# Kernel optimization log

Hardware: AMD Instinct MI355X
Metric: run time of the kernel (lower is better)

The kernel has to match this reference:

```python
import jax, jax.numpy as jnp
from jax import lax
import numpy as np

D_MODEL = 2048
BATCH = 16
SEQ = 256
DEPTH = 4
DEC_BATCH = 8
DEC_SEQ = 1024

GRID_W = 64
N_AB = (DEPTH + 1) // 2
N_POOL = DEPTH // 2
C_A = D_MODEL // 2
HEAD_A = 64
H_A = C_A // HEAD_A
DECAY_LORA = 64
ICLR_LORA = 64
GATE_LORA = 160
C_B = D_MODEL // 2
HEAD_B = 128
H_B = C_B // HEAD_B
CONV_W = 3
CHUNK = 64
C_PA = 3 * C_A + 2 * DECAY_LORA + 2 * ICLR_LORA + GATE_LORA
C_PB = 4 * C_B + 4 * H_B
C_IN = C_PA + C_PB
POOL_WINDOWS = (2, 4, 8, 16)
N_POOL_GROUPS = 4
C_G = D_MODEL // N_POOL_GROUPS
D_FF = ((8 * D_MODEL + 3 * 256 - 1) // (3 * 256)) * 256
RMS_EPS = 1e-6
GN_EPS = 64e-5


def _rmsnorm(x, w):
    xf = x.astype(jnp.float32)
    y = xf * lax.rsqrt(jnp.mean(xf * xf, -1, keepdims=True) + RMS_EPS)
    return (y * w.astype(jnp.float32)).astype(x.dtype)


def _l2norm(x, eps):
    return x * lax.rsqrt(jnp.sum(x * x, -1, keepdims=True) + eps)


def _from_prev(x, axis):
    pad = [(0, 0)] * x.ndim
    pad[axis] = (1, 0)
    return lax.slice_in_dim(jnp.pad(x, pad), 0, x.shape[axis], axis=axis)


def _from_next(x, axis):
    pad = [(0, 0)] * x.ndim
    pad[axis] = (0, 1)
    return lax.slice_in_dim(jnp.pad(x, pad), 1, x.shape[axis] + 1, axis=axis)


def _token_shift(p, grid):
    b, t, ch = p.shape
    if grid:
        rows = t // GRID_W
        p4 = p.reshape(b, rows, GRID_W, ch // 4, 4)
        s = jnp.stack([_from_prev(p4[..., 0], 2), _from_next(p4[..., 1], 2),
                       _from_prev(p4[..., 2], 1), _from_next(p4[..., 3], 1)], -1)
    else:
        p2 = p.reshape(b, t, ch // 2, 2)
        s = jnp.stack([_from_prev(p2[..., 0], 1), _from_next(p2[..., 1], 1)], -1)
    return s.reshape(b, t, ch)


def _centred_dwconv(x, w):
    t = x.shape[1]
    half = CONV_W // 2
    xp = jnp.pad(x, ((0, 0), (half, CONV_W - 1 - half), (0, 0)))
    return sum(xp[:, j:j + t] * w[j] for j in range(CONV_W))


def _groupnorm_heads(y, w, b):
    mu = jnp.mean(y, -1, keepdims=True)
    var = jnp.mean(jnp.square(y - mu), -1, keepdims=True)
    return (y - mu) * lax.rsqrt(var + GN_EPS) * w + b


def _rwkv7_scan(r, w, k, v, a, bb, s0, reverse):
    def step(S, inp):
        r_t, w_t, k_t, v_t, a_t, b_t = inp
        sa = jnp.einsum('bhvk,bhk->bhv', S, a_t)
        S = S * w_t[:, :, None, :] + sa[..., None] * b_t[:, :, None, :] + v_t[..., None] * k_t[:, :, None, :]
        return S, jnp.einsum('bhvk,bhk->bhv', S, r_t)
    xs = tuple(jnp.moveaxis(z, 1, 0) for z in (r, w, k, v, a, bb))
    S, ys = lax.scan(step, s0, xs, reverse=reverse)
    return jnp.moveaxis(ys, 0, 1), S


def _gdn_chunked(q, k, v, g, beta, s0):
    bn, t, h, dk = q.shape
    dv = v.shape[-1]
    n = t // CHUNK

    def blk(z):
        return jnp.moveaxis(z.reshape(bn, n, CHUNK, *z.shape[2:]), 3, 2)
    q = blk(q) * (dk ** -0.5)
    k = blk(k)
    v = blk(v)
    beta = blk(beta)
    g = jnp.cumsum(blk(g), axis=-1)
    idx = jnp.arange(CHUNK)
    incl = idx[:, None] >= idx[None, :]
    strict = idx[:, None] > idx[None, :]
    decay = jnp.exp(jnp.where(incl, g[..., :, None] - g[..., None, :], -jnp.inf))
    kb = k * beta[..., None]
    lmat = jnp.einsum('bnhik,bnhjk->bnhij', kb, k) * decay * strict
    amat = lmat + jnp.eye(CHUNK, dtype=lmat.dtype)
    rhs = jnp.concatenate([v * beta[..., None], kb * jnp.exp(g)[..., None]], -1)
    sol = lax.linalg.triangular_solve(amat, rhs, left_side=True, lower=True, unit_diagonal=True)
    u, wy = sol[..., :dv], sol[..., dv:]
    attn = jnp.einsum('bnhik,bnhjk->bnhij', q, k) * decay
    qg = q * jnp.exp(g)[..., None]
    g_last = g[..., -1]
    k_dec = k * jnp.exp(g_last[..., None] - g)[..., None]

    def step(S, inp):
        qg_c, w_c, u_c, attn_c, kd_c, gl_c = inp
        v_new = u_c - jnp.einsum('bhck,bhkv->bhcv', w_c, S)
        o = jnp.einsum('bhck,bhkv->bhcv', qg_c, S) + jnp.einsum('bhij,bhjv->bhiv', attn_c, v_new)
        S = S * jnp.exp(gl_c)[..., None, None] + jnp.einsum('bhck,bhcv->bhkv', kd_c, v_new)
        return S, o
    xs = tuple(jnp.moveaxis(z, 1, 0) for z in (qg, wy, u, attn, k_dec, g_last))
    S, o = lax.scan(step, s0, xs)
    o = jnp.transpose(o, (1, 0, 3, 2, 4)).reshape(bn, t, h, dv)
    return o, S


def _mixer_ab(h, grid, s_rwkv0, s_delta0, w_in, w_out, mu, w0, w2, a0, a2, g2, k_k, k_a, r_k,
              ln_w, ln_b, conv_w, a_log, dt_bias, gn_w):
    f32 = jnp.float32
    b, t, _ = h.shape
    p = h @ w_in
    pa = p[..., :C_PA]
    pa = (pa + (_token_shift(pa, grid) - pa) * mu).astype(f32)
    r, k, v, w_lo, a_lo, g_lo = jnp.split(
        pa, [C_A, 2 * C_A, 3 * C_A, 3 * C_A + 2 * DECAY_LORA, 3 * C_A + 2 * DECAY_LORA + 2 * ICLR_LORA], -1)
    w_lo = jnp.tanh(w_lo.reshape(b, t, 2, DECAY_LORA))
    a_lo = a_lo.reshape(b, t, 2, ICLR_LORA)
    w_log = -jax.nn.softplus(-(w0 + jnp.einsum('btdr,drc->btdc', w_lo, w2))) - 0.5
    decay = jnp.exp(-jnp.exp(w_log))
    iclr = jax.nn.sigmoid(a0 + jnp.einsum('btdr,drc->btdc', a_lo, a2))
    gate = jax.nn.sigmoid(g_lo) @ g2

    def heads(z):
        return z.reshape(b, t, H_A, HEAD_A)
    kk = _l2norm(heads(k * k_k), 1e-12)
    rh, vh = heads(r), heads(v)
    lnw, lnb = ln_w.reshape(H_A, HEAD_A), ln_b.reshape(H_A, HEAD_A)
    ys, fin_a = [], []
    for d in range(2):
        k_d = heads(k * (1 + (iclr[:, :, d] - 1) * k_a))
        y_d, s_d = _rwkv7_scan(rh, heads(decay[:, :, d]), k_d, vh, -kk, kk * heads(iclr[:, :, d]),
                               s_rwkv0[:, d].astype(f32), d == 1)
        ys.append(_groupnorm_heads(y_d, lnw, lnb) + jnp.sum(rh * k_d * r_k, -1, keepdims=True) * vh)
        fin_a.append(s_d)
    o_a = (ys[0] + ys[1]).reshape(b, t, C_A) * gate
    pb = p[..., C_PA:]
    qkv = jax.nn.silu(_centred_dwconv(pb[..., :3 * C_B], conv_w)).astype(f32)
    qd, kd, vd = jnp.split(qkv, 3, -1)
    qd = _l2norm(qd.reshape(b, t, H_B, HEAD_B), 1e-6)
    kd = _l2norm(kd.reshape(b, t, H_B, HEAD_B), 1e-6)
    vd = vd.reshape(b, t, H_B, HEAD_B)
    z = pb[..., 3 * C_B:4 * C_B].astype(f32).reshape(b, t, H_B, HEAD_B)
    beta = jax.nn.sigmoid(pb[..., 4 * C_B:4 * C_B + 2 * H_B].astype(f32)).reshape(b, t, 2, H_B)
    alpha = pb[..., 4 * C_B + 2 * H_B:].astype(f32).reshape(b, t, 2, H_B)
    g_log = -jnp.exp(a_log) * jax.nn.softplus(alpha + dt_bias)
    o_f, s_f = _gdn_chunked(qd, kd, vd, g_log[:, :, 0], beta[:, :, 0], s_delta0[:, 0].astype(f32))
    fl = lambda u_: jnp.flip(u_, 1)
    o_r, s_r = _gdn_chunked(fl(qd), fl(kd), fl(vd), fl(g_log[:, :, 1]), fl(beta[:, :, 1]),
                            s_delta0[:, 1].astype(f32))
    o_bd = o_f + fl(o_r)
    o_bd = o_bd * lax.rsqrt(jnp.mean(o_bd * o_bd, -1, keepdims=True) + RMS_EPS) * gn_w * jax.nn.silu(z)
    o_b = o_bd.reshape(b, t, C_B)
    out = jnp.concatenate([o_a, o_b], -1).astype(h.dtype) @ w_out
    return out, jnp.stack(fin_a, 1).astype(h.dtype), jnp.stack([s_f, s_r], 1).astype(h.dtype)


def _multiscale_pool(h, w_pool, scale):
    f32 = jnp.float32
    b, t, _ = h.shape
    hf = h.astype(f32)
    cs = jnp.pad(jnp.cumsum(hf, 1), ((0, 0), (1, 0), (0, 0)))
    pos = jnp.arange(t)
    means = []
    for gi, win in enumerate(POOL_WINDOWS):
        lo = jnp.clip(pos - win // 2, 0, t)
        hi = jnp.clip(pos - win // 2 + win, 0, t)
        cg = cs[..., gi * C_G:(gi + 1) * C_G]
        s = jnp.take(cg, hi, axis=1) - jnp.take(cg, lo, axis=1)
        means.append(s / (hi - lo).astype(f32)[:, None])
    p = jnp.stack(means, 2) - hf.reshape(b, t, N_POOL_GROUPS, C_G)
    y = jnp.einsum('btgc,gce->btge', p, w_pool).reshape(b, t, D_MODEL)
    return (y * scale).astype(h.dtype)


def _swiglu(h, wg, wu, wd):
    return (jax.nn.silu(h @ wg) * (h @ wu)) @ wd


def _trunk(x, cond, grid, s_rwkv0, s_delta0, shared, ab, pool, keep_state):
    mod_w, mod_b, norm_mix_w, norm_ffn_w, norm_final_w, w_gate, w_up, w_down = shared
    pool_w, pool_scale = pool
    cond_act = jax.nn.silu(cond)
    st_r, st_d = [], []
    for l in range(DEPTH):
        mod = (cond_act @ mod_w[l] + mod_b[l]).reshape(cond.shape[0], 1, 6, D_MODEL)
        shift_m, scale_m, gate_m, shift_f, scale_f, gate_f = (mod[:, :, j] for j in range(6))
        h = _rmsnorm(x, norm_mix_w[l]) * (1 + scale_m) + shift_m
        i = l // 2
        if l % 2 == 0:
            out, s_r, s_d = _mixer_ab(h, grid, s_rwkv0[:, i], s_delta0[:, i], *(prm[i] for prm in ab))
            if keep_state:
                st_r.append(s_r)
                st_d.append(s_d)
        else:
            out = _multiscale_pool(h, pool_w[i], pool_scale[i])
        x = x + gate_m * out
        h = _rmsnorm(x, norm_ffn_w[l]) * (1 + scale_f) + shift_f
        x = x + gate_f * _swiglu(h, w_gate[l], w_up[l], w_down[l])
    y = _rmsnorm(x, norm_final_w)
    if keep_state:
        return y, jnp.stack(st_r, 1), jnp.stack(st_d, 1)
    return y, None, None


def setup_inputs(seed: int = 0) -> dict:
    key = jax.random.key(seed)
    ks = iter(jax.random.split(key, 48))
    f32 = jnp.float32
    D = D_MODEL

    def nrm(shape, s):
        return jax.random.normal(next(ks), shape, f32) * s

    def uni(shape, lo, hi):
        return jax.random.uniform(next(ks), shape, f32, minval=lo, maxval=hi)

    dt = jnp.exp(uni((N_AB, 2, H_B), float(np.log(1e-3)), float(np.log(1e-1))))
    return {
        'x_prompt': nrm((BATCH, SEQ, D), 1.0),
        'x_sample': nrm((DEC_BATCH, DEC_SEQ, D), 1.0),
        'state_rwkv': nrm((DEC_BATCH, N_AB, 2, H_A, HEAD_A, HEAD_A), 1.0),
        'state_delta': nrm((DEC_BATCH, N_AB, 2, H_B, HEAD_B, HEAD_B), 0.3),
        'c': nrm((DEC_BATCH, D), 1.0),
        'c_ctx': nrm((D,), 1.0),
        'mod_w': nrm((DEPTH, D, 6 * D), 0.5 * D ** -0.5),
# ... rest of the reference not shown
```

## Files before the change

kernel.hip:

```cpp
#include <hip/hip_runtime.h>
#include <cstdio>
#include <cstdint>

namespace pg8 {
#define PG8_LAS __attribute__((address_space(3)))
typedef unsigned short bf16_t;
typedef short bf16x8 __attribute__((ext_vector_type(8)));
typedef float f32x4 __attribute__((ext_vector_type(4)));
typedef unsigned u32x4 __attribute__((ext_vector_type(4)));
constexpr int BM = 256, BK = 64, HALF = 128, HTB = HALF * BK * 2  , STAGE_BYTES = 8 * HTB, NXCD = 8, WGM = 8;

__host__ __device__ __forceinline__ int lds_byte(int r, int c) { const int st = (r >> 4) * 2 + (c >> 5), rr = r & 15, cc = c & 31, ob = rr * 64 + cc * 2; return st * 1024 + (ob ^ (((ob >> 9) & 1) << 5)); }
__host__ __device__ __forceinline__ void stage_rc(int b, int& R, int& C) { const int st = b / 1024, sb = b % 1024, swz = sb ^ (((sb >> 9) & 1) << 5); R = (st >> 1) * 16 + swz / 64; C = (st & 1) * 32 + (swz % 64) / 2; }
__host__ __device__ __forceinline__ int perm32(int rho) { const int n = rho >> 4, i = rho & 15; return 8 * (i >> 2) + 4 * n + (i & 3); }

struct Unit { int pm, pn; };
struct Gemm { const bf16_t* A; const bf16_t* Bt; int M, N, K, lda, ldb, gsh, gk; };

struct StaticOrder {
    int nM, nN, nwg, G, c;
    __host__ __device__ void init(int M, int N, int G_, int c_) { nM = M / BM; nN = N / BM; nwg = nM * nN; G = G_; c = c_; }
    __host__ __device__ bool next(int i, Unit& u) const {
        const long L = (long)i * G + c; if (L >= nwg) return false;
        int wgid = (int)L; { const int q = nwg / NXCD, r = nwg % NXCD, xcd = wgid % NXCD, off = wgid / NXCD; wgid = (xcd < r ? xcd * (q + 1) : r * (q + 1) + (xcd - r) * q) + off; }
// ... 286 lines not shown
            if (og + 1u == (tg + 1u) * nx) xb_add(&bar[XB_TOPGEN], 1u);
            else XB_SPIN(xb_ld(&bar[XB_TOPGEN]) == tg, bar);
            __builtin_amdgcn_fence(__ATOMIC_ACQUIRE, "agent");
            xb_add(&bar[XB_XGEN(b.x)], 1u);
            asm volatile("s_waitcnt vmcnt(0)" ::: "memory");
        } else {
            XB_SPIN(xb_ld(&bar[XB_XGEN(b.x)]) == gen, bar);
            __builtin_amdgcn_fence(__ATOMIC_ACQUIRE, "agent");
            asm volatile("s_waitcnt vmcnt(0)" ::: "memory");
        }
    }
    __syncthreads();
}

enum { I_XP = 0, I_XS, I_SRW, I_SDL, I_C, I_CCTX, I_MODW, I_MODB, I_NMIX, I_NFFN, I_NFIN, I_WIN, I_WOUT, I_MU, I_W0, I_W2, I_A0, I_A2, I_G2, I_KK, I_KA, I_RK, I_LNW, I_LNB,
       I_CONVW, I_ALOG, I_DTB, I_GNW, I_POOLW, I_POOLS, I_WG, I_WU, I_WD, N_IN };
struct Args { const float* in[N_IN]; float* out; unsigned char* ws; int ph_lo, ph_hi; };
constexpr size_t OUT_SRW = (size_t)NTOK * D, OUT_SDL = OUT_SRW + (size_t)16 * 2 * 2 * 16 * 64 * 64;

__device__ __forceinline__ void conv_item(const float* W, int K, int N, bf16* WT, int drow0, LAS float* scr, int kb, int nb, int lane) {
    const int k0 = 64 * kb, n0 = 32 * nb;
#pragma unroll 8
    for (int i = 0; i < 32; ++i) { const int kk = 2 * i + (lane >> 5); scr[kk * 33 + (lane & 31)] = W[(size_t)(k0 + kk) * N + n0 + (lane & 31)]; }
    LDS_WAIT(); asm volatile("" ::: "memory");
    const int c = lane & 7;
#pragma unroll
    for (int j = 0; j < 4; ++j) { const int n = (lane >> 3) + 8 * j; const LAS float* s = scr + (8 * c) * 33 + n;
        v4u o; o.x = pk2(s[0 * 33], s[1 * 33]); o.y = pk2(s[2 * 33], s[3 * 33]); o.z = pk2(s[4 * 33], s[5 * 33]); o.w = pk2(s[6 * 33], s[7 * 33]);
        *(v4u*)(WT + (size_t)(drow0 + n) * K + k0 + 8 * c) = o; }
    LDS_WAIT(); asm volatile("" ::: "memory");
}
__device__ __forceinline__ int win_row(int n) { return n < 3072 ? n : (n < CPA ? PC_LORA + (n - 3072) : (n < CPA + 4096 ? PC_GDN + (n - CPA) : n)); }

__device__ __forceinline__ void ph_pre(const Args& a, LAS unsigned char* lds) {
    const int tid = opaque_tid(), lane = tid & 63, wave = __builtin_amdgcn_readfirstlane(tid >> 6);
    const int G = gridDim.x;
    LAS float* ca = (LAS float*)lds;
    LAS float* red = (LAS float*)(lds + 2048 * 9 * 4);
    for (int i = tid; i < 9 * 2048; i += NTHR) { const int c = i / 2048, k = i - c * 2048; const float v = c == 0 ? a.in[I_CCTX][k] : a.in[I_C][(c - 1) * 2048 + k]; ca[k * 9 + c] = siluf_(v); }
    __syncthreads();
    float* MOD = (float*)(a.ws + WS_MOD);
    for (int task = blockIdx.x; task < 4 * 96; task += G) {
        const int l = task / 96, cb = task - l * 96;
        const float* wp = a.in[I_MODW] + ((size_t)l * 2048 + wave * 256) * 12288 + cb * 128 + lane * 2;
        float acc[9][2];
#pragma unroll
        for (int c = 0; c < 9; ++c) { acc[c][0] = 0.f; acc[c][1] = 0.f; }
        for (int k8 = 0; k8 < 256; k8 += 8) {
            f32x2 wv[8];
#pragma unroll
            for (int j = 0; j < 8; ++j) wv[j] = *(const f32x2*)(wp + (size_t)(k8 + j) * 12288);
#pragma unroll
            for (int j = 0; j < 8; ++j) { const LAS float* cp = ca + (wave * 256 + k8 + j) * 9;
#pragma unroll
                for (int c = 0; c < 9; ++c) { const float s = cp[c]; acc[c][0] += s * wv[j].x; acc[c][1] += s * wv[j].y; } }
        }
#pragma unroll
        for (int c = 0; c < 9; ++c) { red[(wave * 18 + c * 2) * 64 + lane] = acc[c][0]; red[(wave * 18 + c * 2 + 1) * 64 + lane] = acc[c][1]; }
        __syncthreads();
        for (int o = tid; o < 9 * 128; o += NTHR) { const int c = o >> 7, col = o & 127, ln = col >> 1, j = col & 1; float s = a.in[I_MODB][l * 12288 + cb * 128 + col];
#pragma unroll
            for (int w = 0; w < 8; ++w) s += red[(w * 18 + c * 2 + j) * 64 + ln];
            MOD[((size_t)l * 9 + c) * 12288 + cb * 128 + col] = s; }
        __syncthreads();
    }
    __syncthreads();
    LAS float* scr = (LAS float*)(lds + wave * 16384);
    const int gw = blockIdx.x * NWAVES + wave, NGW = G * NWAVES;
    bf16* WIN = (bf16*)(a.ws + WS_WIN); bf16* WOUT = (bf16*)(a.ws + WS_WOUT); bf16* WGU = (bf16*)(a.ws + WS_WGU); bf16* WDN = (bf16*)(a.ws + WS_WDN); bf16* WPOOL = (bf16*)(a.ws + WS_WPOOL);
    constexpr int IT_WIN = 32 * 238, IT_WOUT = 32 * 64, IT_GU = 32 * 176, IT_DN = 88 * 64, IT_POOL = 8 * 16;
    constexpr int NITEMS = 2 * IT_WIN + 2 * IT_WOUT + 8 * IT_GU + 4 * IT_DN + 8 * IT_POOL;
    for (int it = gw; it < NITEMS; it += NGW) {
        int r = it;
        if (r < 2 * IT_WIN) { const int i = r / IT_WIN; r -= i * IT_WIN; const int kb = r / 238, nb = r - kb * 238;
            conv_item(a.in[I_WIN] + (size_t)i * 2048 * 7616, 2048, 7616, WIN + (size_t)i * PW * 2048, win_row(32 * nb), scr, kb, nb, lane); continue; } r -= 2 * IT_WIN;
        if (r < 2 * IT_WOUT) { const int i = r / IT_WOUT; r -= i * IT_WOUT; const int kb = r / 64, nb = r - kb * 64;
            conv_item(a.in[I_WOUT] + (size_t)i * 2048 * 2048, 2048, 2048, WOUT + (size_t)i * 2048 * 2048, 32 * nb, scr, kb, nb, lane); continue; } r -= 2 * IT_WOUT;
        if (r < 8 * IT_GU) { const int li = r / IT_GU; r -= li * IT_GU; const int l = li >> 1, up = li & 1; const int kb = r / 176, nb = r - kb * 176; const int n0 = 32 * nb;
            conv_item(a.in[up ? I_WU : I_WG] + (size_t)l * 2048 * DFF, 2048, DFF, WGU + (size_t)l * 11264 * 2048, (n0 >> 7) * 256 + up * 128 + (n0 & 127), scr, kb, nb, lane); continue; } r -= 8 * IT_GU;
        if (r < 4 * IT_DN) { const int l = r / IT_DN; r -= l * IT_DN; const int kb = r / 64, nb = r - kb * 64;
            conv_item(a.in[I_WD] + (size_t)l * DFF * 2048, DFF, 2048, WDN + (size_t)l * 2048 * DFF, 32 * nb, scr, kb, nb, lane); continue; } r -= 4 * IT_DN;
        { const int ig = r / IT_POOL; r -= ig * IT_POOL; const int kb = r / 16, nb = r - kb * 16;
            conv_item(a.in[I_POOLW] + (size_t)ig * 512 * 512, 512, 512, WPOOL + (size_t)ig * 512 * 512, 32 * nb, scr, kb, nb, lane); }
    }
    { bf16* LW = (bf16*)(a.ws + WS_LORA); const int gt = blockIdx.x * NTHR + tid, NGT = G * NTHR;
        for (int idx = gt; idx < 8 * 65536; idx += NGT) { const int mat = idx >> 16, n = (idx >> 6) & 1023, k = idx & 63;
            const float v = (mat < 4 ? a.in[I_W2] : a.in[I_A2])[((size_t)(mat & 3) * 64 + k) * 1024 + n]; LW[idx] = (bf16)f2bf(v); }
        for (int idx = gt; idx < 2 * 1024 * 160; idx += NGT) { const int i2 = idx / (1024 * 160), r = idx - i2 * 1024 * 160, n = r / 160, k = r - n * 160;
            LW[8 * 65536 + idx] = (bf16)f2bf(a.in[I_G2][((size_t)i2 * 160 + k) * 1024 + n]); } }
    for (int r = gw; r < 128; r += NGW) { bf16* row = WIN + ((size_t)(r >> 6) * PW + 7616 + (r & 63)) * 2048; const v4u z = {0u, 0u, 0u, 0u};
#pragma unroll
        for (int j = 0; j < 4; ++j) *(v4u*)(row + (j * 64 + lane) * 8) = z; }
}

__device__ __forceinline__ void ph_norm(const Args& a, int l, int which) {
    const int tid = opaque_tid(), lane = tid & 63, wave = __builtin_amdgcn_readfirstlane(tid >> 6);
    const int gw = blockIdx.x * NWAVES + wave, NGW = gridDim.x * NWAVES;
    const float* nw = a.in[which ? I_NFFN : I_NMIX] + l * 2048;
    const float* MOD = (const float*)(a.ws + WS_MOD) + (size_t)l * 9 * 12288;
    bf16* H = (bf16*)(a.ws + WS_H);
    const bool from_in = (l == 0 && which == 0);
    for (int m = gw; m < NTOK; m += NGW) {
        const float* xr = from_in ? (m < NPROMPT ? a.in[I_XP] + (size_t)m * D : a.in[I_XS] + (size_t)(m - NPROMPT) * D) : a.out + (size_t)m * D;
        const int cond = m < NPROMPT ? 0 : 1 + ((m - NPROMPT) >> 10);
        const float* sh = MOD + (size_t)cond * 12288 + (which ? 3 : 0) * 2048; const float* sc = sh + 2048;
        f32x4 v[8]; float s = 0.f;
#pragma unroll
        for (int j = 0; j < 8; ++j) { v[j] = *(const f32x4*)(xr + 4 * lane + 256 * j); s += (v[j].x * v[j].x + v[j].y * v[j].y) + (v[j].z * v[j].z + v[j].w * v[j].w); }
        const float rstd = 1.0f / sqrtf(wave_sum(s) * (1.0f / D) + RMS_EPS);
#pragma unroll
        for (int j = 0; j < 8; ++j) { const int c = 4 * lane + 256 * j; const f32x4 w = *(const f32x4*)(nw + c), s1 = *(const f32x4*)(sc + c), s0 = *(const f32x4*)(sh + c);
            const f32x4 y = (v[j] * rstd) * w * (s1 + 1.0f) + s0;
            v2u o; o.x = pk2(y.x, y.y); o.y = pk2(y.z, y.w); *(v2u*)(H + (size_t)m * D + c) = o; }
    }
}
__device__ __forceinline__ void ph_final(const Args& a) {
    const int tid = opaque_tid(), lane = tid & 63, wave = __builtin_amdgcn_readfirstlane(tid >> 6);
// ... 82 lines not shown
#pragma unroll
    for (int p = 0; p < 2; ++p)
#pragma unroll
        for (int j = 0; j < 4; ++j) { const int e0 = 2 * j - 4 * p; const bool on = ((lane >> 2) & 3) == q && (e0 == (lane & 3) || e0 + 1 == (lane & 3)) && (j >> 1) == p;
            sel[p].u[j] = on ? (((lane & 1) == 0) ? 0x00003F80u : 0x3F800000u) : 0u; }
    bool mlt[4], mle[4]; f32x4 eye;
#pragma unroll
    for (int n = 0; n < 4; ++n) { mlt[n] = (4 * q + n) < c; mle[n] = (4 * q + n) <= c; eye[n] = (4 * q + n) == c ? 1.f : 0.f; }
    const int nch = T >> 4;
    const int kof = (3 + d) * 1024, bof = (5 + d) * 1024, lof = (7 + d) * 1024;
    v2u nr[4], na[4], nk[4], nb[4], nlw[4], nv[4];
    { const int tok = d ? T - 1 - c : c; const int mrow = row0 + tok; const bf16* rw = RW + (((size_t)(mrow >> 4) * 16 + h) * 9) * 1024 + (mrow & 15) * 16 + 4 * q;
#pragma unroll
        for (int g = 0; g < 4; ++g) { nr[g] = *(const v2u*)(rw + 256 * g); na[g] = *(const v2u*)(rw + 1024 + 256 * g); nk[g] = *(const v2u*)(rw + kof + 256 * g); nb[g] = *(const v2u*)(rw + bof + 256 * g); nlw[g] = *(const v2u*)(rw + lof + 256 * g); nv[g] = *(const v2u*)(rw + 2048 + 256 * g); } }
    for (int ch = 0; ch < nch; ++ch) {
        Frag f_at[2], f_rt[2], f_bt[2], f_kt[2], f_bh[2], f_kh[2], f_v[2];
#pragma unroll
        for (int g = 0; g < 4; ++g) {
            const int ks = g >> 1, hf = g & 1;
            float lw_[4] = {bflo(nlw[g].x), bfhi(nlw[g].x), bflo(nlw[g].y), bfhi(nlw[g].y)};
            float r_[4] = {bflo(nr[g].x), bfhi(nr[g].x), bflo(nr[g].y), bfhi(nr[g].y)}, a_[4] = {bflo(na[g].x), bfhi(na[g].x), bflo(na[g].y), bfhi(na[g].y)};
            float k_[4] = {bflo(nk[g].x), bfhi(nk[g].x), bflo(nk[g].y), bfhi(nk[g].y)}, b_[4] = {bflo(nb[g].x), bfhi(nb[g].x), bflo(nb[g].y), bfhi(nb[g].y)};
            float at[4], rt[4], bt[4], kt[4], bh[4], kh[4];
#pragma unroll
            for (int n = 0; n < 4; ++n) {
                const float G = row_scan16(lw_[n]); const float E1 = __builtin_amdgcn_exp2f(G), E2 = __builtin_amdgcn_rcpf(E1); const float E3 = DPP_SHR(E1, 1, 1.0f);
                const float ec = lane_get(E1, (lane & 48) | 15); wscr[(g * 4 + n) * 64 + lane] = ec;
                at[n] = a_[n] * E3; rt[n] = r_[n] * E1; bt[n] = b_[n] * E2; kt[n] = k_[n] * E2; bh[n] = bt[n] * ec; kh[n] = kt[n] * ec;
            }
            f_at[ks].u[2 * hf] = cvtpk(at[0], at[1]); f_at[ks].u[2 * hf + 1] = cvtpk(at[2], at[3]); f_rt[ks].u[2 * hf] = cvtpk(rt[0], rt[1]); f_rt[ks].u[2 * hf + 1] = cvtpk(rt[2], rt[3]);
            f_bt[ks].u[2 * hf] = cvtpk(bt[0], bt[1]); f_bt[ks].u[2 * hf + 1] = cvtpk(bt[2], bt[3]); f_kt[ks].u[2 * hf] = cvtpk(kt[0], kt[1]); f_kt[ks].u[2 * hf + 1] = cvtpk(kt[2], kt[3]);
            f_bh[ks].u[2 * hf] = cvtpk(bh[0], bh[1]); f_bh[ks].u[2 * hf + 1] = cvtpk(bh[2], bh[3]); f_kh[ks].u[2 * hf] = cvtpk(kh[0], kh[1]); f_kh[ks].u[2 * hf + 1] = cvtpk(kh[2], kh[3]);
            f_v[ks].u[2 * hf] = nv[g].x; f_v[ks].u[2 * hf + 1] = nv[g].y;
            __builtin_amdgcn_sched_barrier(0);
        }
        LAS v2u* sV = (LAS v2u*)(wscr + 3072); LAS v4u* sBK = (LAS v4u*)(wscr + 1024);
#pragma unroll
        for (int g = 0; g < 4; ++g) { const f32x4 dv = mma(f_v[g >> 1], sel[g & 1], F4Z); sV[g * 64 + lane] = (v2u){cvtpk(dv.x, dv.y), cvtpk(dv.z, dv.w)};
            const Frag fb = feed2(mma(f_bh[g >> 1], sel[g & 1], F4Z), mma(f_kh[g >> 1], sel[g & 1], F4Z)); sBK[g * 64 + lane] = (v4u){fb.u[0], fb.u[1], fb.u[2], fb.u[3]}; }
        __builtin_amdgcn_sched_barrier(0);
        f32x4 dLab = mma(f_at[1], f_bt[1], mma(f_at[0], f_bt[0], F4Z));
        f32x4 dLabT = mma(f_bt[1], f_at[1], mma(f_bt[0], f_at[0], F4Z));
        f32x4 dLakT = mma(f_kt[1], f_at[1], mma(f_kt[0], f_at[0], F4Z));
        f32x4 dArbT = mma(f_bt[1], f_rt[1], mma(f_bt[0], f_rt[0], F4Z));
        f32x4 dArkT = mma(f_kt[1], f_rt[1], mma(f_kt[0], f_rt[0], F4Z));
#pragma unroll
        for (int n = 0; n < 4; ++n) { dLab[n] = (c < 4 * q + n) ? dLab[n] : 0.f; dLabT[n] = mlt[n] ? dLabT[n] : 0.f; dLakT[n] = mlt[n] ? dLakT[n] : 0.f; dArbT[n] = mle[n] ? dArbT[n] : 0.f; dArkT[n] = mle[n] ? dArkT[n] : 0.f; }
        const Frag fTT = feed1(tri_inv_T(dLab, dLabT, eye)), fLakT = feed1(dLakT), fArbT = feed1(dArbT), fArkT = feed1(dArkT);
        __builtin_amdgcn_sched_barrier(0);
        { const int chn = ch + 1 < nch ? ch + 1 : ch; const int tok = d ? T - 1 - (16 * chn + c) : 16 * chn + c; const int mrow = row0 + tok; const bf16* rw = RW + (((size_t)(mrow >> 4) * 16 + h) * 9) * 1024 + (mrow & 15) * 16 + 4 * q;
#pragma unroll
            for (int g = 0; g < 4; ++g) { nr[g] = *(const v2u*)(rw + 256 * g); na[g] = *(const v2u*)(rw + 1024 + 256 * g); nk[g] = *(const v2u*)(rw + kof + 256 * g); nb[g] = *(const v2u*)(rw + bof + 256 * g); nlw[g] = *(const v2u*)(rw + lof + 256 * g); nv[g] = *(const v2u*)(rw + 2048 + 256 * g); } }
        __builtin_amdgcn_sched_barrier(0);
        v2u pSA[4];
        const int tokbase = 16 * ch + 4 * q;
#pragma unroll
        for (int vt = 0; vt < 4; ++vt) {
            const Frag fS0 = feed2(S[0][vt], S[1][vt]), fS1 = feed2(S[2][vt], S[3][vt]); const v2u pv = sV[vt * 64 + lane]; Frag fV; fV.u[0] = pv.x; fV.u[1] = pv.y; fV.u[2] = 0u; fV.u[3] = 0u;
            f32x4 rhs = mma(f_at[1], fS1, mma(f_at[0], fS0, F4Z)); rhs = mma(fLakT, fV, rhs);
            const f32x4 sa = mma(fTT, feed1(rhs), F4Z); pSA[vt].x = cvtpk(sa.x, sa.y); pSA[vt].y = cvtpk(sa.z, sa.w);
            Frag fSA; fSA.u[0] = pSA[vt].x; fSA.u[1] = pSA[vt].y; fSA.u[2] = 0u; fSA.u[3] = 0u;
            f32x4 y = mma(f_rt[1], fS1, mma(f_rt[0], fS0, F4Z)); y = mma(fArbT, fSA, y); y = mma(fArkT, fV, y);
#pragma unroll
            for (int n = 0; n < 4; ++n) wscr[2048 + (vt * 4 + n) * 64 + lane] = y[n];
            __builtin_amdgcn_sched_barrier(0);
        }
#pragma unroll
// ... 97 lines not shown
        for (int ks = 0; ks < 4; ++ks) { fX[ks] = scale_frag(nk[ks], beta * eG); fQg[ks] = scale_frag(nq[ks], eG * 0.08838834764831845f); }
        const int tokbase = 16 * ch + 4 * q;
#pragma unroll
        for (int vt = 0; vt < 2; ++vt) {
            f32x4 M = F4Z, o = F4Z;
#pragma unroll
            for (int ks = 0; ks < 4; ++ks) { const Frag fS = feed2(S[2 * ks][vt], S[2 * ks + 1][vt]); M = mma(fX[ks], fS, M); o = mma(fQg[ks], fS, o); }
            f32x4 rhs;
#pragma unroll
            for (int n = 0; n < 4; ++n) rhs[n] = Brow[n] * dV[vt][n] - M[n];
            const Frag fVn = feed1(mma(fTT, feed1(rhs), F4Z));
            o = mma(fAtT, fVn, o);
#pragma unroll
            for (int n = 0; n < 4; ++n) { const int t = tokbase + n; const int tok = d ? T - 1 - t : t; const int mrow = row0 + tok; O[(((size_t)(mrow >> 4) * 8 + h) * 8 + 2 * vb + vt) * 256 + (mrow & 15) * 16 + c] = (bf16)f2bf(o[n]); }
#pragma unroll
            for (int kt = 0; kt < 8; ++kt) { const v2u w = sKd[kt * 64 + lane]; Frag fK; fK.u[0] = w.x; fK.u[1] = w.y; fK.u[2] = 0u; fK.u[3] = 0u; S[kt][vt] = mma(fK, fVn, S[kt][vt] * eGC); }
        }
        asm volatile("" ::: "memory");
        { const int chn = ch + 1 < nch ? ch + 1 : ch; const int tok = d ? T - 1 - (16 * chn + c) : 16 * chn + c; const size_t row = row0 + tok; const bf16* gd = GD + ((((row >> 4) * 8 + h) * 3) * 8) * 256 + (row & 15) * 16 + 4 * q;
#pragma unroll
            for (int ks = 0; ks < 4; ++ks) { const v2u k0 = *(const v2u*)(gd + 2048 + 512 * ks), k1 = *(const v2u*)(gd + 2048 + 512 * ks + 256), q0 = *(const v2u*)(gd + 512 * ks), q1 = *(const v2u*)(gd + 512 * ks + 256);
                nk[ks].u[0] = k0.x; nk[ks].u[1] = k0.y; nk[ks].u[2] = k1.x; nk[ks].u[3] = k1.y; nq[ks].u[0] = q0.x; nq[ks].u[1] = q0.y; nq[ks].u[2] = q1.x; nq[ks].u[3] = q1.y; }
            { const v2u v0 = *(const v2u*)(gd + 4096 + 512 * vb), v1 = *(const v2u*)(gd + 4096 + 512 * vb + 256); nv.u[0] = v0.x; nv.u[1] = v0.y; nv.u[2] = v1.x; nv.u[3] = v1.y; }
            nbeta = BETA[row * 16 + d * 8 + h]; ng = GG[row * 16 + d * 8 + h]; }
    }
    if (s < 16) { float* so = a.out + OUT_SDL + ((((size_t)s * 2 + i) * 2 + d) * 8 + h) * 16384 + 32 * vb + c;
#pragma unroll
        for (int kt = 0; kt < 8; ++kt)
#pragma unroll
            for (int vt = 0; vt < 2; ++vt)
#pragma unroll
                for (int n = 0; n < 4; ++n) so[(16 * kt + 4 * q + n) * 128 + 16 * vt] = S[kt][vt][n]; }
}
__device__ __forceinline__ void ph_scan(const Args& a, LAS unsigned char* lds, int i) {
    const int tid = opaque_tid(), lane = tid & 63, wave = __builtin_amdgcn_readfirstlane(tid >> 6);
    LAS float* wscr = (LAS float*)(lds + wave * 14336);
    const int G = gridDim.x;
    for (int task = wave * G + blockIdx.x; task < 2304; task += NWAVES * G) {
        if (task >= 256 && task < 512) { const int t = task - 256; rwkv_task(a, i, 16 + (t >> 5), (t & 31) >> 1, t & 1, lane, wscr); }
        else if (task >= 1024 && task < 1536) { const int t = task - 1024; rwkv_task(a, i, t >> 5, (t & 31) >> 1, t & 1, lane, wscr); }
    }
    asm volatile("" ::: "memory");
    for (int task = wave * G + blockIdx.x; task < 2304; task += NWAVES * G) {
        if (task < 256 || task >= 1536) { const int t = task < 256 ? task : task - 1536 + 256; const int s = t >> 6, r = t & 63; gdn_task(a, i, s, r >> 3, (r >> 2) & 1, r & 3, lane, wscr); }
        else if (task >= 512 && task < 1024) { const int t = task - 512; const int s = 16 + (t >> 6), r = t & 63; gdn_task(a, i, s, r >> 3, (r >> 2) & 1, r & 3, lane, wscr); }
    }
}
__device__ __forceinline__ void tok_info(int m, bool& samp, int& T, int& t) { samp = m >= NPROMPT; T = samp ? 1024 : 256; t = samp ? ((m - NPROMPT) & 1023) : (m & 255); }
__device__ __forceinline__ void shift_nb(bool samp, int T, int t, int n, int& dt, bool& valid) {
    if (!samp) { if (n & 1) { dt = 1; valid = t + 1 < T; } else { dt = -1; valid = t > 0; } }
    else { const int col = t & 63, row = t >> 6;
        if (n == 0) { dt = -1; valid = col > 0; } else if (n == 1) { dt = 1; valid = col < 63; } else if (n == 2) { dt = -64; valid = row > 0; } else { dt = 64; valid = row < 15; } }
}
constexpr int LA_LD = 424;
__device__ __forceinline__ void ph_prep(const Args& a, LAS unsigned char* lds, int i) {
    const int tid = opaque_tid(), lane = tid & 63, wave = __builtin_amdgcn_readfirstlane(tid >> 6);
    const int c = lane & 15, q = lane >> 4;
    const bf16* P = (const bf16*)(a.ws + WS_P);
    bf16* RW = (bf16*)(a.ws + WS_SC); constexpr size_t S1 = (size_t)NTOK * 1024;
    bf16* GD = RW + 9 * S1; float* GT = (float*)(RW + 12 * S1);
    float* BON = (float*)(a.ws + WS_SMALL); float* BETA = BON + (size_t)NTOK * 32; float* GG = BETA + (size_t)NTOK * 16;
    const float* MU = a.in[I_MU] + i * CPA;
    const bf16* W2T = (const bf16*)(a.ws + WS_LORA) + (size_t)i * 2 * 1024 * 64;
    const bf16* A2T = (const bf16*)(a.ws + WS_LORA) + (size_t)4 * 1024 * 64 + (size_t)i * 2 * 1024 * 64;
    const bf16* G2T = (const bf16*)(a.ws + WS_LORA) + (size_t)8 * 1024 * 64 + (size_t)i * 1024 * 160;
    LAS bf16* la = (LAS bf16*)lds;
    LAS float* lpar = (LAS float*)(lds + 40960);
    LAS float* lcw = (LAS float*)(lds + 40960 + 40960);
    for (int idx = tid; idx < 10 * 1024; idx += NTHR) { const int p = idx >> 10, ch = idx & 1023;
        const float v = p < 3 ? MU[p * 1024 + ch] : (p == 3 ? a.in[I_KK][i * 1024 + ch] : (p == 4 ? a.in[I_KA][i * 1024 + ch] : (p == 5 ? a.in[I_RK][i * 1024 + ch] : (p < 8 ? a.in[I_W0][(i * 2 + p - 6) * 1024 + ch] : a.in[I_A0][(i * 2 + p - 8) * 1024 + ch]))));
        lpar[idx] = v; }
    for (int idx = tid; idx < 3 * 3072; idx += NTHR) lcw[idx] = a.in[I_CONVW][(size_t)i * 3 * 3072 + idx];
    __syncthreads();
    for (int tile = blockIdx.x; tile < NTOK / 48; tile += gridDim.x) {
        const int m0 = tile * 48;
#ifdef PREP_DUP_A
        for (int rep = 0; rep < 2; ++rep)
#endif
        for (int it = 0; it < 10; ++it) {
// ... 134 lines not shown
#pragma unroll
            for (int g = 0; g < 8; ++g) { const int ch = 16 * g + 4 * q; const v2u zz = *(const v2u*)(P + (size_t)m * PW + PC_Z + h * 128 + ch); const f32x4 gwv = *(const f32x4*)(gnw + ch);
                v2u w; w.x = pk2(ov[g][0] * rs * gwv.x * siluf_(bflo(zz.x)), ov[g][1] * rs * gwv.y * siluf_(bfhi(zz.x))); w.y = pk2(ov[g][2] * rs * gwv.z * siluf_(bflo(zz.y)), ov[g][3] * rs * gwv.w * siluf_(bfhi(zz.y)));
                *(v2u*)(O + (size_t)m * D + 1024 + h * 128 + ch) = w; } }
    }
}

constexpr int PH_PER_LAYER = 9, N_PHASES = 2 + 4 * PH_PER_LAYER;
__host__ __device__ inline bool phase_exists(int ph) { if (ph == 0 || ph == N_PHASES - 1) return true; const int l = (ph - 1) / PH_PER_LAYER, k = (ph - 1) % PH_PER_LAYER; return (l & 1) ? !(k == 2 || k == 3 || k == 4) : true; }

#define RUN(ph) (a.ph_lo <= (ph) && (ph) < a.ph_hi)
#define SEAM(ph) do { if ((ph) + 1 < a.ph_hi) xcd_barrier(bar); } while (0)
#define SEAMX(ph) xcd_barrier(bar)
template <int L> __device__ __forceinline__ void run_layer(const Args& a, LAS unsigned char* lds, const XcdBarrier& bar) {
    constexpr int l = L, pb = 1 + PH_PER_LAYER * L, i = L >> 1;
    const int G = gridDim.x, bx = blockIdx.x;
    bf16* H = (bf16*)(a.ws + WS_H); bf16* O = (bf16*)(a.ws + WS_O); bf16* P = (bf16*)(a.ws + WS_P);
    const float* modl = (const float*)(a.ws + WS_MOD) + (size_t)l * 9 * 12288;
    if (RUN(pb + 0)) { ph_norm(a, l, 0); SEAM(pb + 0); }
#ifdef DUP_NORM
    if (RUN(pb + 0)) { ph_norm(a, l, 0); SEAMX(pb + 0); }
#endif
    if constexpr ((L & 1) == 0) {
        if (RUN(pb + 1)) { pg8::Gemm g{H, (const bf16*)(a.ws + WS_WIN) + (size_t)i * PW * 2048, NTOK, PW, 2048, 2048, 2048, 0, 0}; pg8::StaticOrder S; S.init(NTOK, PW, G, bx);
            pg8::EpiBf16 E{P, PW}; pg8::gemm_phase<pg8::EpiBf16, pg8::StaticOrder, true, true>(lds, g, S, E); SEAM(pb + 1); }
#ifdef DUP_GIN
        if (RUN(pb + 1)) { pg8::Gemm g{H, (const bf16*)(a.ws + WS_WIN) + (size_t)i * PW * 2048, NTOK, PW, 2048, 2048, 2048, 0, 0}; pg8::StaticOrder S; S.init(NTOK, PW, G, bx);
            pg8::EpiBf16 E{P, PW}; pg8::gemm_phase<pg8::EpiBf16, pg8::StaticOrder, true, true>(lds, g, S, E); SEAMX(pb + 1); }
#endif
        if (RUN(pb + 2)) { ph_prep(a, lds, i); SEAM(pb + 2); }
#ifdef DUP_PREP
        if (RUN(pb + 2)) { ph_prep(a, lds, i); SEAMX(pb + 2); }
#endif
        if (RUN(pb + 3)) { ph_scan(a, lds, i); SEAM(pb + 3); }
#ifdef DUP_SCAN
        if (RUN(pb + 3)) { ph_scan(a, lds, i); SEAMX(pb + 3); }
#endif
        if (RUN(pb + 4)) { ph_post(a, i); SEAM(pb + 4); }
#ifdef DUP_POST
        if (RUN(pb + 4)) { ph_post(a, i); SEAMX(pb + 4); }
#endif
        if (RUN(pb + 5)) { pg8::Gemm g{O, (const bf16*)(a.ws + WS_WOUT) + (size_t)i * 2048 * 2048, NTOK, 2048, 2048, 2048, 2048, 0, 0}; pg8::StaticOrder S; S.init(NTOK, 2048, G, bx);
            pg8::EpiResid E{l == 0 ? a.in[I_XP] : nullptr, a.in[I_XS], a.out, modl + 2 * 2048, nullptr};
            pg8::gemm_phase<pg8::EpiResid, pg8::StaticOrder, true, true>(lds, g, S, E); SEAM(pb + 5); }
    } else {
        if (RUN(pb + 1)) { ph_pool(a); SEAM(pb + 1); }
#ifdef DUP_POOL
        if (RUN(pb + 1)) { ph_pool(a); SEAMX(pb + 1); }
#endif
        if (RUN(pb + 5)) { pg8::Gemm g{O, (const bf16*)(a.ws + WS_WPOOL) + (size_t)i * 2048 * 512, NTOK, 2048, 512, 2048, 512, 1, 512}; pg8::StaticOrder S; S.init(NTOK, 2048, G, bx);
            pg8::EpiResid E{nullptr, nullptr, a.out, modl + 2 * 2048, a.in[I_POOLS] + i * 2048};
            pg8::gemm_phase<pg8::EpiResid, pg8::StaticOrder, true, true>(lds, g, S, E); SEAM(pb + 5); }
    }
    if (RUN(pb + 6)) { ph_norm(a, l, 1); SEAM(pb + 6); }
    if (RUN(pb + 7)) { pg8::Gemm g{H, (const bf16*)(a.ws + WS_WGU) + (size_t)l * 11264 * 2048, NTOK, 11264, 2048, 2048, 2048, 0, 0}; pg8::StaticOrder S; S.init(NTOK, 11264, G, bx);
        pg8::EpiSwiGLU E{P, DFF}; pg8::gemm_phase<pg8::EpiSwiGLU, pg8::StaticOrder, true, true>(lds, g, S, E); SEAM(pb + 7); }
#ifdef DUP_GGU
    if (RUN(pb + 7)) { pg8::Gemm g{H, (const bf16*)(a.ws + WS_WGU) + (size_t)l * 11264 * 2048, NTOK, 11264, 2048, 2048, 2048, 0, 0}; pg8::StaticOrder S; S.init(NTOK, 11264, G, bx);
        pg8::EpiSwiGLU E{P, DFF}; pg8::gemm_phase<pg8::EpiSwiGLU, pg8::StaticOrder, true, true>(lds, g, S, E); SEAMX(pb + 7); }
#endif
    if (RUN(pb + 8)) { pg8::Gemm g{P, (const bf16*)(a.ws + WS_WDN) + (size_t)l * 2048 * DFF, NTOK, 2048, DFF, DFF, DFF, 0, 0}; pg8::StaticOrder S; S.init(NTOK, 2048, G, bx);
        pg8::EpiResid E{nullptr, nullptr, a.out, modl + 5 * 2048, nullptr};
        pg8::gemm_phase<pg8::EpiResid, pg8::StaticOrder, true, true>(lds, g, S, E); SEAM(pb + 8); }
}

__global__ void __launch_bounds__(NTHR, 2) fwd(Args a) {
    extern __shared__ __attribute__((aligned(16))) unsigned char lds_raw[];
    LAS unsigned char* lds = (LAS unsigned char*)lds_raw;
    const int tid = threadIdx.x;
// ... 47 lines not shown
```

Before: 6.087 ms.

## Defer second half of weight conversion into layer-0 scan phase idle waves

Weight fp32->bf16 conversion is split into two sets: the pre-phase converts only the set for layers 0/1 (set 0), and the set for layers 2/3 is converted during the layer-0 scan phase by waves 0 and 4+, which appear to be underused there. This moves conversion work off the critical pre-phase and overlaps it with the recurrent scan. It also relaxes a scheduling barrier in the scan's fragment setup to fire only on the second iteration. The risk is that it lengthens the scan phase if those waves are not actually idle, and the converted weights must be ready before layer 2 uses them.

```diff
diff --git a/kernel.hip b/kernel.hip
--- a/kernel.hip
+++ b/kernel.hip
@@ -342,6 +342,21 @@
 }
 __device__ __forceinline__ int win_row(int n) { return n < 3072 ? n : (n < CPA ? PC_LORA + (n - 3072) : (n < CPA + 4096 ? PC_GDN + (n - CPA) : n)); }
 
+constexpr int IT_WIN = 32 * 238, IT_WOUT = 32 * 64, IT_GU = 32 * 176, IT_DN = 88 * 64, IT_POOL = 8 * 16;
+constexpr int CONV_SET_ITEMS = IT_WIN + IT_WOUT + 4 * IT_GU + 2 * IT_DN + 4 * IT_POOL;
+__device__ __forceinline__ void conv_set(const Args& a, int s, int r, LAS float* scr, int lane) {
+    bf16* WIN = (bf16*)(a.ws + WS_WIN); bf16* WOUT = (bf16*)(a.ws + WS_WOUT); bf16* WGU = (bf16*)(a.ws + WS_WGU); bf16* WDN = (bf16*)(a.ws + WS_WDN); bf16* WPOOL = (bf16*)(a.ws + WS_WPOOL);
+    if (r < IT_WIN) { const int kb = r / 238, nb = r - kb * 238;
+        conv_item(a.in[I_WIN] + (size_t)s * 2048 * 7616, 2048, 7616, WIN + (size_t)s * PW * 2048, win_row(32 * nb), scr, kb, nb, lane); return; } r -= IT_WIN;
+    if (r < IT_WOUT) { const int kb = r / 64, nb = r - kb * 64;
+        conv_item(a.in[I_WOUT] + (size_t)s * 2048 * 2048, 2048, 2048, WOUT + (size_t)s * 2048 * 2048, 32 * nb, scr, kb, nb, lane); return; } r -= IT_WOUT;
+    if (r < 4 * IT_GU) { const int li = r / IT_GU; r -= li * IT_GU; const int l = 2 * s + (li >> 1), up = li & 1; const int kb = r / 176, nb = r - kb * 176; const int n0 = 32 * nb;
+        conv_item(a.in[up ? I_WU : I_WG] + (size_t)l * 2048 * DFF, 2048, DFF, WGU + (size_t)l * 11264 * 2048, (n0 >> 7) * 256 + up * 128 + (n0 & 127), scr, kb, nb, lane); return; } r -= 4 * IT_GU;
+    if (r < 2 * IT_DN) { const int li = r / IT_DN; r -= li * IT_DN; const int l = 2 * s + li; const int kb = r / 64, nb = r - kb * 64;
+        conv_item(a.in[I_WD] + (size_t)l * DFF * 2048, DFF, 2048, WDN + (size_t)l * 2048 * DFF, 32 * nb, scr, kb, nb, lane); return; } r -= 2 * IT_DN;
+    { const int g = r / IT_POOL; r -= g * IT_POOL; const int ig = s * 4 + g; const int kb = r / 16, nb = r - kb * 16;
+        conv_item(a.in[I_POOLW] + (size_t)ig * 512 * 512, 512, 512, WPOOL + (size_t)ig * 512 * 512, 32 * nb, scr, kb, nb, lane); }
+}
 __device__ __forceinline__ void ph_pre(const Args& a, LAS unsigned char* lds) {
     const int tid = opaque_tid(), lane = tid & 63, wave = __builtin_amdgcn_readfirstlane(tid >> 6);
     const int G = gridDim.x;
@@ -377,22 +392,8 @@
     __syncthreads();
     LAS float* scr = (LAS float*)(lds + wave * 16384);
     const int gw = blockIdx.x * NWAVES + wave, NGW = G * NWAVES;
-    bf16* WIN = (bf16*)(a.ws + WS_WIN); bf16* WOUT = (bf16*)(a.ws + WS_WOUT); bf16* WGU = (bf16*)(a.ws + WS_WGU); bf16* WDN = (bf16*)(a.ws + WS_WDN); bf16* WPOOL = (bf16*)(a.ws + WS_WPOOL);
-    constexpr int IT_WIN = 32 * 238, IT_WOUT = 32 * 64, IT_GU = 32 * 176, IT_DN = 88 * 64, IT_POOL = 8 * 16;
-    constexpr int NITEMS = 2 * IT_WIN + 2 * IT_WOUT + 8 * IT_GU + 4 * IT_DN + 8 * IT_POOL;
-    for (int it = gw; it < NITEMS; it += NGW) {
-        int r = it;
-        if (r < 2 * IT_WIN) { const int i = r / IT_WIN; r -= i * IT_WIN; const int kb = r / 238, nb = r - kb * 238;
-            conv_item(a.in[I_WIN] + (size_t)i * 2048 * 7616, 2048, 7616, WIN + (size_t)i * PW * 2048, win_row(32 * nb), scr, kb, nb, lane); continue; } r -= 2 * IT_WIN;
-        if (r < 2 * IT_WOUT) { const int i = r / IT_WOUT; r -= i * IT_WOUT; const int kb = r / 64, nb = r - kb * 64;
-            conv_item(a.in[I_WOUT] + (size_t)i * 2048 * 2048, 2048, 2048, WOUT + (size_t)i * 2048 * 2048, 32 * nb, scr, kb, nb, lane); continue; } r -= 2 * IT_WOUT;
-        if (r < 8 * IT_GU) { const int li = r / IT_GU; r -= li * IT_GU; const int l = li >> 1, up = li & 1; const int kb = r / 176, nb = r - kb * 176; const int n0 = 32 * nb;
-            conv_item(a.in[up ? I_WU : I_WG] + (size_t)l * 2048 * DFF, 2048, DFF, WGU + (size_t)l * 11264 * 2048, (n0 >> 7) * 256 + up * 128 + (n0 & 127), scr, kb, nb, lane); continue; } r -= 8 * IT_GU;
-        if (r < 4 * IT_DN) { const int l = r / IT_DN; r -= l * IT_DN; const int kb = r / 64, nb = r - kb * 64;
-            conv_item(a.in[I_WD] + (size_t)l * DFF * 2048, DFF, 2048, WDN + (size_t)l * 2048 * DFF, 32 * nb, scr, kb, nb, lane); continue; } r -= 4 * IT_DN;
-        { const int ig = r / IT_POOL; r -= ig * IT_POOL; const int kb = r / 16, nb = r - kb * 16;
-            conv_item(a.in[I_POOLW] + (size_t)ig * 512 * 512, 512, 512, WPOOL + (size_t)ig * 512 * 512, 32 * nb, scr, kb, nb, lane); }
-    }
+    bf16* WIN = (bf16*)(a.ws + WS_WIN);
+    for (int it = gw; it < CONV_SET_ITEMS; it += NGW) conv_set(a, 0, it, scr, lane);
     { bf16* LW = (bf16*)(a.ws + WS_LORA); const int gt = blockIdx.x * NTHR + tid, NGT = G * NTHR;
         for (int idx = gt; idx < 8 * 65536; idx += NGT) { const int mat = idx >> 16, n = (idx >> 6) & 1023, k = idx & 63;
             const float v = (mat < 4 ? a.in[I_W2] : a.in[I_A2])[((size_t)(mat & 3) * 64 + k) * 1024 + n]; LW[idx] = (bf16)f2bf(v); }
@@ -541,7 +542,7 @@
             f_bt[ks].u[2 * hf] = cvtpk(bt[0], bt[1]); f_bt[ks].u[2 * hf + 1] = cvtpk(bt[2], bt[3]); f_kt[ks].u[2 * hf] = cvtpk(kt[0], kt[1]); f_kt[ks].u[2 * hf + 1] = cvtpk(kt[2], kt[3]);
             f_bh[ks].u[2 * hf] = cvtpk(bh[0], bh[1]); f_bh[ks].u[2 * hf + 1] = cvtpk(bh[2], bh[3]); f_kh[ks].u[2 * hf] = cvtpk(kh[0], kh[1]); f_kh[ks].u[2 * hf + 1] = cvtpk(kh[2], kh[3]);
             f_v[ks].u[2 * hf] = nv[g].x; f_v[ks].u[2 * hf + 1] = nv[g].y;
-            __builtin_amdgcn_sched_barrier(0);
+            if (g == 1) __builtin_amdgcn_sched_barrier(0);
         }
         LAS v2u* sV = (LAS v2u*)(wscr + 3072); LAS v4u* sBK = (LAS v4u*)(wscr + 1024);
 #pragma unroll
@@ -705,19 +706,28 @@
 #pragma unroll
                 for (int n = 0; n < 4; ++n) so[(16 * kt + 4 * q + n) * 128 + 16 * vt] = S[kt][vt][n]; }
 }
-__device__ __forceinline__ void ph_scan(const Args& a, LAS unsigned char* lds, int i) {
+__device__ __forceinline__ void ph_scan(const Args& a, LAS unsigned char* lds, int i, bool convert_late) {
     const int tid = opaque_tid(), lane = tid & 63, wave = __builtin_amdgcn_readfirstlane(tid >> 6);
     LAS float* wscr = (LAS float*)(lds + wave * 14336);
     const int G = gridDim.x;
+#ifdef SCAN_DUP_RW
+    for (int rep = 0; rep < 2; ++rep)
+#endif
     for (int task = wave * G + blockIdx.x; task < 2304; task += NWAVES * G) {
         if (task >= 256 && task < 512) { const int t = task - 256; rwkv_task(a, i, 16 + (t >> 5), (t & 31) >> 1, t & 1, lane, wscr); }
         else if (task >= 1024 && task < 1536) { const int t = task - 1024; rwkv_task(a, i, t >> 5, (t & 31) >> 1, t & 1, lane, wscr); }
     }
     asm volatile("" ::: "memory");
+#ifdef SCAN_DUP_GD
+    for (int rep = 0; rep < 2; ++rep)
+#endif
     for (int task = wave * G + blockIdx.x; task < 2304; task += NWAVES * G) {
         if (task < 256 || task >= 1536) { const int t = task < 256 ? task : task - 1536 + 256; const int s = t >> 6, r = t & 63; gdn_task(a, i, s, r >> 3, (r >> 2) & 1, r & 3, lane, wscr); }
         else if (task >= 512 && task < 1024) { const int t = task - 512; const int s = 16 + (t >> 6), r = t & 63; gdn_task(a, i, s, r >> 3, (r >> 2) & 1, r & 3, lane, wscr); }
     }
+    if (convert_late && (wave == 0 || wave >= 4)) { const int rank = blockIdx.x * 5 + (wave == 0 ? 0 : wave - 3);
+        asm volatile("s_waitcnt lgkmcnt(0)" ::: "memory");
+        for (int it = rank; it < CONV_SET_ITEMS; it += 5 * G) conv_set(a, 1, it, (LAS float*)wscr, lane); }
 }
 __device__ __forceinline__ void tok_info(int m, bool& samp, int& T, int& t) { samp = m >= NPROMPT; T = samp ? 1024 : 256; t = samp ? ((m - NPROMPT) & 1023) : (m & 255); }
 __device__ __forceinline__ void shift_nb(bool samp, int T, int t, int n, int& dt, bool& valid) {
@@ -918,9 +928,9 @@
 #ifdef DUP_PREP
         if (RUN(pb + 2)) { ph_prep(a, lds, i); SEAMX(pb + 2); }
 #endif
-        if (RUN(pb + 3)) { ph_scan(a, lds, i); SEAM(pb + 3); }
+        if (RUN(pb + 3)) { ph_scan(a, lds, i, l == 0); SEAM(pb + 3); }
 #ifdef DUP_SCAN
-        if (RUN(pb + 3)) { ph_scan(a, lds, i); SEAMX(pb + 3); }
+        if (RUN(pb + 3)) { ph_scan(a, lds, i, l == 0); SEAMX(pb + 3); }
 #endif
         if (RUN(pb + 4)) { ph_post(a, i); SEAM(pb + 4); }
 #ifdef DUP_POST
```

Result: no change. 6.027 ms (-1.0%).
